# Performance work log

Hardware: AMD Instinct MI355X
Metric: run time of the kernel (lower is better)

Reference implementation:

```python
"""Hybrid streaming-encoder block (1 layer): Conformer-style macaron SwiGLU pair around a
Hymba-style parallel-head-group token mixer that combines RetNet multi-scale retention and
GLA gated linear attention, both in chunk-causal chunkwise-recurrent form (chunk = 64 frames).

Inputs:  x (BATCH, SEQ, D_MODEL) float32 plus per-layer parameters stacked on a leading DEPTH axis.
Output:  (BATCH, SEQ, D_MODEL).
"""
import jax, jax.numpy as jnp
from jax import lax
import numpy as np

D_MODEL = 1024
BATCH = 4
SEQ = 4096
DEPTH = 1

CHUNK = 64
RMS_EPS = 1e-6
ROPE_BASE = 10000.0
RET_HEADS = 4
RET_V = D_MODEL // 2
RET_QK = RET_V // 2
GLA_HEADS = 4
GLA_V = D_MODEL - RET_V
GLA_QK = GLA_V // 2
GLA_GATE_RANK = 16
GLA_GATE_NORM = 16.0
MIX_WIDTH = RET_V + GLA_V
IN_SIZES = (RET_QK, RET_QK, RET_V, RET_V, GLA_QK, GLA_QK, GLA_V, GLA_V, GLA_GATE_RANK)
IN_WIDTH = sum(IN_SIZES)
D_FF = ((8 * D_MODEL // 3 + 127) // 128) * 128


def rms_norm(x, g):
    xf = x.astype(jnp.float32)
    y = xf * lax.rsqrt(jnp.mean(xf * xf, axis=-1, keepdims=True) + RMS_EPS)
    return (y * g.astype(jnp.float32)).astype(x.dtype)


def swiglu(h, w_gate, w_up, w_down):
    return (jax.nn.silu(h @ w_gate) * (h @ w_up)) @ w_down


def split_heads(t, n_heads):
    b, t_len, w = t.shape
    return t.reshape(b, t_len, n_heads, w // n_heads).transpose(0, 2, 1, 3)


def merge_heads(t):
    b, h, t_len, d = t.shape
    return t.transpose(0, 2, 1, 3).reshape(b, t_len, h * d)


def rotary(t, pos):
    dk = t.shape[-1]
    half = dk // 2
    inv = ROPE_BASE ** (-jnp.arange(half, dtype=jnp.float32) * 2.0 / dk)
    ang = pos[:, None] * inv[None, :]
    cos, sin = jnp.cos(ang), jnp.sin(ang)
    t1, t2 = t[..., :half], t[..., half:]
    return jnp.concatenate([t1 * cos - t2 * sin, t1 * sin + t2 * cos], axis=-1)


def head_rms(o):
    return o * lax.rsqrt(jnp.mean(o * o, axis=-1, keepdims=True) + RMS_EPS)


def chunk_decay_attention(q, k, v, log_a):
    """Chunk-causal decayed linear attention.
    q, k: (B, H, T, dk); v: (B, H, T, dv); log_a: (b, H, T, dk or 1), log decay <= 0.
    Frame i reads key j of its own chunk with decay exp(-|Bc_i - Bc_j|) (product of the
    per-step decays between them) and all earlier chunks through the recurrent state
    S_t = diag(a_t) S_{t-1} + k_t^T v_t. Returns (B, H, T, dv) float32."""
    bsz, n_h, t_len, dk = q.shape
    n_chunks = t_len // CHUNK
    per_key = log_a.shape[-1] != 1
    qf, kf, vf = (z.astype(jnp.float32) for z in (q, k, v))
    la = log_a.astype(jnp.float32)

    def to_chunks(z):
        return z.reshape(z.shape[0], z.shape[1], n_chunks, CHUNK, z.shape[-1]).transpose(2, 0, 1, 3, 4)

    b_cum = jnp.cumsum(to_chunks(la), axis=3)
    xs = (to_chunks(qf), to_chunks(kf), to_chunks(vf), b_cum)

    def step(state, inp):
        q_c, k_c, v_c, b_c = inp
        decay = jnp.exp(-jnp.abs(b_c[..., :, None, :] - b_c[..., None, :, :]))
        if per_key:
            scores = jnp.einsum('bhik,bhjk,bhijk->bhij', q_c, k_c, decay)
        else:
            scores = jnp.einsum('bhik,bhjk->bhij', q_c, k_c) * decay[..., 0]
        out = (jnp.einsum('bhij,bhjv->bhiv', scores, v_c)
               + jnp.einsum('bhik,bhkv->bhiv', q_c * jnp.exp(b_c), state))
        b_last = b_c[..., -1:, :]
        state = (jnp.exp(b_last[..., 0, :])[..., None] * state
                 + jnp.einsum('bhjk,bhjv->bhkv', k_c * jnp.exp(b_last - b_c), v_c))
        return state, out

    s0 = jnp.zeros((bsz, n_h, dk, v.shape[-1]), jnp.float32)
    _, outs = lax.scan(step, s0, xs)
    return outs.transpose(1, 2, 0, 3, 4).reshape(bsz, n_h, t_len, v.shape[-1])


def hybrid_mixer(h, w_in, ret_norm_g, gla_w_a2, gla_b_a, gla_norm_g, w_out):
    t_len = h.shape[1]
    pos = jnp.arange(t_len, dtype=jnp.float32)
    proj = h @ w_in
    offsets = [int(o) for o in np.cumsum(IN_SIZES)[:-1]]
    (r_q, r_k, r_v, r_g, g_q, g_k, g_v, g_g, g_low) = jnp.split(proj, offsets, axis=-1)

    rdk = RET_QK // RET_HEADS
    rq = rotary(split_heads(r_q, RET_HEADS), pos)
    rk = rotary(split_heads(r_k, RET_HEADS), pos) * (rdk ** -0.5)
    rv = split_heads(r_v, RET_HEADS)
    log_gamma = jnp.log(1.0 - 2.0 ** (-5.0 - jnp.arange(RET_HEADS, dtype=jnp.float32)))
    ret_log_a = jnp.broadcast_to(log_gamma[None, :, None, None], (1, RET_HEADS, t_len, 1))
    o_ret = head_rms(chunk_decay_attention(rq, rk, rv, ret_log_a))
    o_ret = (merge_heads(o_ret) * ret_norm_g.astype(jnp.float32)).astype(h.dtype) * jax.nn.silu(r_g)

    gdk = GLA_QK // GLA_HEADS
    gq = split_heads(g_q, GLA_HEADS) * (gdk ** -0.5)
    gk = split_heads(g_k, GLA_HEADS)
    gv = split_heads(g_v, GLA_HEADS)
    gate_logit = (g_low @ gla_w_a2 + gla_b_a).astype(jnp.float32)
    gla_log_a = split_heads(jax.nn.log_sigmoid(gate_logit) / GLA_GATE_NORM, GLA_HEADS)
    o_gla = head_rms(chunk_decay_attention(gq, gk, gv, gla_log_a))
    o_gla = (merge_heads(o_gla) * gla_norm_g.astype(jnp.float32)).astype(h.dtype) * jax.nn.silu(g_g)

    return jnp.concatenate([o_ret, o_gla], axis=-1) @ w_out


def setup_inputs(seed: int = 0) -> dict:
    key = jax.random.key(seed)
    ks = jax.random.split(key, 20)
    f32 = jnp.float32

    def nrm(k, shape, fan_in):
        return jax.random.normal(k, shape, f32) * (fan_in ** -0.5)

    def gain(k, shape):
        return 1.0 + 0.02 * jax.random.normal(k, shape, f32)

    return {
        "x": jax.random.normal(ks[0], (BATCH, SEQ, D_MODEL), f32),
        "ffn1_norm_g": gain(ks[1], (DEPTH, D_MODEL)),
        "ffn1_w_gate": nrm(ks[2], (DEPTH, D_MODEL, D_FF), D_MODEL),
        "ffn1_w_up": nrm(ks[3], (DEPTH, D_MODEL, D_FF), D_MODEL),
        "ffn1_w_down": nrm(ks[4], (DEPTH, D_FF, D_MODEL), D_FF),
        "mix_norm_g": gain(ks[5], (DEPTH, D_MODEL)),
        "w_in": nrm(ks[6], (DEPTH, D_MODEL, IN_WIDTH), D_MODEL),
        "ret_norm_g": gain(ks[7], (DEPTH, RET_V)),
        "gla_w_a2": nrm(ks[8], (DEPTH, GLA_GATE_RANK, GLA_QK), GLA_GATE_RANK),
        "gla_b_a": 0.1 * jax.random.normal(ks[9], (DEPTH, GLA_QK), f32),
        "gla_norm_g": gain(ks[10], (DEPTH, GLA_V)),
        "w_out": nrm(ks[11], (DEPTH, MIX_WIDTH, D_MODEL), MIX_WIDTH),
        "ffn2_norm_g": gain(ks[12], (DEPTH, D_MODEL)),
        "ffn2_w_gate": nrm(ks[13], (DEPTH, D_MODEL, D_FF), D_MODEL),
        "ffn2_w_up": nrm(ks[14], (DEPTH, D_MODEL, D_FF), D_MODEL),
        "ffn2_w_down": nrm(ks[15], (DEPTH, D_FF, D_MODEL), D_FF),
        "final_norm_g": gain(ks[16], (D_MODEL,)),
    }


def reference(x, ffn1_norm_g, ffn1_w_gate, ffn1_w_up, ffn1_w_down, mix_norm_g, w_in,
              ret_norm_g, gla_w_a2, gla_b_a, gla_norm_g, w_out, ffn2_norm_g,
              ffn2_w_gate, ffn2_w_up, ffn2_w_down, final_norm_g):
    for l in range(DEPTH):
        x = x + 0.5 * swiglu(rms_norm(x, ffn1_norm_g[l]), ffn1_w_gate[l], ffn1_w_up[l], ffn1_w_down[l])
        x = x + hybrid_mixer(rms_norm(x, mix_norm_g[l]), w_in[l], ret_norm_g[l], gla_w_a2[l],
                             gla_b_a[l], gla_norm_g[l], w_out[l])
        x = x + 0.5 * swiglu(rms_norm(x, ffn2_norm_g[l]), ffn2_w_gate[l], ffn2_w_up[l], ffn2_w_down[l])
    return rms_norm(x, final_norm_g)
```

## Files before the change

### kernel.hip

```cpp
#include <hip/hip_runtime.h>
#include <cstdio>
#include <cstdint>
#include <hip/hip_cooperative_groups.h>
namespace pg8 {
#define PG8_LAS __attribute__((address_space(3)))
typedef unsigned short bf16_t;
typedef short bf16x8 __attribute__((ext_vector_type(8)));
typedef float f32x4 __attribute__((ext_vector_type(4)));
typedef unsigned u32x4 __attribute__((ext_vector_type(4)));
constexpr int BM = 256, BK = 64, HALF = 128, HTB = HALF * BK * 2  , STAGE_BYTES = 8 * HTB, NXCD = 8, WGM = 8;

__host__ __device__ __forceinline__ int lds_byte(int r, int c) { const int st = (r >> 4) * 2 + (c >> 5), rr = r & 15, cc = c & 31, ob = rr * 64 + cc * 2; return st * 1024 + (ob ^ (((ob >> 9) & 1) << 5)); }
__host__ __device__ __forceinline__ void stage_rc(int b, int& R, int& C) { const int st = b / 1024, sb = b % 1024, swz = sb ^ (((sb >> 9) & 1) << 5); R = (st >> 1) * 16 + swz / 64; C = (st & 1) * 32 + (swz % 64) / 2; }
__host__ __device__ __forceinline__ int perm32(int rho) { const int n = rho >> 4, i = rho & 15; return 8 * (i >> 2) + 4 * n + (i & 3); }

struct Unit { int pm, pn, ord; };
struct Gemm { const bf16_t* A; const bf16_t* Bt; int M, N, K; };

struct StaticOrder {
    int nM, nN, nwg, G, c;
    __host__ __device__ void init(int M, int N, int G_, int c_) { nM = M / BM; nN = N / BM; nwg = nM * nN; G = G_; c = c_; }
    __host__ __device__ bool next(int i, Unit& u) const {
        const long L = (long)i * G + c; if (L >= nwg) return false;
        int wgid = (int)L; { const int q = nwg / NXCD, r = nwg % NXCD, xcd = wgid % NXCD, off = wgid / NXCD; wgid = (xcd < r ? xcd * (q + 1) : r * (q + 1) + (xcd - r) * q) + off; }
// ... 127 lines not shown
            PG8_BAR; PG8_WAIT_L(0); PG8_MMA(1, 0, At, B0); PG8_BAR; PG8_SCHED;
            PG8_STAGE(PG8_SB(1, 1), b3 + hstep, voffB);
            PG8_WAIT_V(6); PG8_BAR; PG8_MMA(1, 1, At, B1); PG8_BAR;
            }
        }
        if constexpr (ALIGN_EPI) { if (wr == 0) PG8_BAR; }
        if constexpr (!Epi::AFTER_DRAIN) { E(acc, cur, wr, wc, fr, fq); S.done(cur); }
        if (!has_next) break;
#pragma unroll
        for (int a = 0; a < 2; ++a)
#pragma unroll
            for (int b = 0; b < 2; ++b)
#pragma unroll
                for (int m = 0; m < 4; ++m)
#pragma unroll
                    for (int n = 0; n < 2; ++n) acc[a][b][m][n] = (f32x4){0.f, 0.f, 0.f, 0.f};
        cur = nxt; cA = nA; cB = nB; ++ui;
        if constexpr (ALIGN_EPI) { if (wr == 1) PG8_BAR; }
    }
    PG8_WAIT_V(0);
    if constexpr (!ALIGN_EPI) { if (wr == 0) PG8_BAR; }
    PG8_BAR;
    if constexpr (Epi::AFTER_DRAIN) { E.fused(acc, cur, wr, wc, fr, fq, lds, wid, lane); S.done(cur); }
#undef PG8_SA
#undef PG8_SB
#undef PG8_STAGE
#undef PG8_LDA
#undef PG8_LDB
#undef PG8_MMA
#undef PG8_WAIT_V
#undef PG8_WAIT_L
#undef PG8_BAR
#undef PG8_SCHED
}
}

#ifndef PG8_SP2
#define PG8_SP2 true
#endif
#ifndef PG8_ALIGN
#define PG8_ALIGN true
#endif
namespace cg = cooperative_groups;
#define GAS __attribute__((address_space(1)))
#define LAS __attribute__((address_space(3)))
typedef unsigned short bf16;
typedef unsigned v4u __attribute__((ext_vector_type(4)));
typedef unsigned v2u __attribute__((ext_vector_type(2)));
typedef float f32x4 __attribute__((ext_vector_type(4)));
typedef float f32x2v __attribute__((ext_vector_type(2)));
typedef short bf16x8 __attribute__((ext_vector_type(8)));

constexpr int NWAVES = 8, NTHR = 512;
constexpr int BATCH = 4, T = 4096, D = 1024, M = BATCH * T, FF = 2816, NGU = 2 * FF, INW = 3088, LDP = 3328, CH = 64, NCH = T / CH;
constexpr int NUNITS = BATCH * 8 * NCH;
constexpr float RMS_EPS = 1e-6f;
constexpr size_t MiB = 1u << 20;
constexpr size_t WS_WGU1 = 0, WS_WD1 = 11 * MiB, WS_WIN = 33 * MiB / 2, WS_WOUT = 23 * MiB, WS_WGU2 = 25 * MiB, WS_WD2 = 36 * MiB;
constexpr size_t WS_TAB = 42 * MiB, WS_DEC = 43 * MiB, WS_H = 46 * MiB, WS_ST = WS_H, WS_PROJ = 78 * MiB, WS_ACT = WS_PROJ, WS_KV = 182 * MiB, WS_O = WS_KV, WS_END = 246 * MiB;
static_assert(WS_WD1 + (size_t)D * FF * 2 <= WS_WIN && WS_WIN + (size_t)LDP * D * 2 <= WS_WOUT && WS_WD2 + (size_t)D * FF * 2 <= WS_TAB, "ws map");
static_assert(WS_PROJ + (size_t)M * LDP * 2 <= WS_KV && WS_KV + (size_t)NUNITS * 8192 * 4 <= WS_END, "ws map");
constexpr size_t WS_CTL = 87 * MiB / 2, CTL_BYTES = 16384, WS_PART1 = 44 * MiB, WS_PART2 = 45 * MiB;
constexpr int LDS_BYTES = 147456, MISC_OFF = 131072 + 64;
constexpr int PB = 144;
constexpr int L_QP = 0, L_QM = 9216, L_KP = 18432, L_KM = 27648, L_QE = 36864, L_VT = 46080, L_PS = 64512, L_BS = 73728, L_LOW = 90368, L_TOT = 94464, L_RED = 96512, L_KDT = 0;

__device__ __forceinline__ unsigned pk2(float lo, float hi) { return pg8::cvt_pk_bf16(lo, hi); }
__device__ __forceinline__ float bf2f(unsigned h) { return __builtin_bit_cast(float, h << 16); }
__device__ __forceinline__ float bflo(unsigned w) { return __builtin_bit_cast(float, w << 16); }
__device__ __forceinline__ float bfhi(unsigned w) { return __builtin_bit_cast(float, w & 0xffff0000u); }
__device__ __forceinline__ float wave_sum(float v) {
#pragma unroll
    for (int o = 1; o < 64; o <<= 1) v += __shfl_xor(v, o);
    return v;
}
__device__ __forceinline__ float silu_f(float g) { return g * __builtin_amdgcn_rcpf(1.0f + __expf(-g)); }

#define XB_TMO      128
#define XB_XCNT(j)  (256  + 64 * (j))
#define XB_XSUB(j)  (1280 + 64 * (j))
#define XB_XGEN(j)  (2304 + 64 * (j))
#define XB_TOP      3328
#define XB_TOPGEN   3392
#define XCD_BAR_WORDS 3456
#define XB_SPIN_CAP (1u << 18)

__device__ __forceinline__ unsigned xb_ld(unsigned* p)              { return __hip_atomic_load(p, __ATOMIC_RELAXED, __HIP_MEMORY_SCOPE_AGENT); }
__device__ __forceinline__ unsigned xb_add(unsigned* p, unsigned v) { return __hip_atomic_fetch_add(p, v, __ATOMIC_RELAXED, __HIP_MEMORY_SCOPE_AGENT); }
__device__ __forceinline__ unsigned xb_xcc_id() { return (unsigned)__builtin_amdgcn_s_getreg((3 << 11) | 20) & 0xFu; }
#define XB_SPIN(cond, bar) do { unsigned _sp = 0; while (cond) { __builtin_amdgcn_s_sleep(1); \
    if ((++_sp & 255u) == 0u) { if (xb_ld(&(bar)[XB_TMO])) break; if (_sp > XB_SPIN_CAP) { atomicAdd(&(bar)[XB_TMO], 1u); break; } } } } while (0)

struct XcdBarrier {
    unsigned* bar; unsigned x;
    volatile LAS unsigned* st;
};

__device__ __forceinline__ XcdBarrier xcd_barrier_post(unsigned* bar, volatile LAS unsigned* st) {
    XcdBarrier b; b.bar = bar; b.x = xb_xcc_id(); b.st = st;
    if (threadIdx.x == 0) (void)xb_add(&bar[XB_XCNT(b.x)], 1u);
    return b;
}
__device__ __forceinline__ void xcd_barrier_complete(unsigned* bar, unsigned x, unsigned& nloc, unsigned& nx) {
    const unsigned G = gridDim.x * gridDim.y * gridDim.z;
    unsigned sum, cnt, mine, sp = 0u;
    for (;;) {
        sum = 0u; cnt = 0u; mine = 0u;
#pragma unroll
        for (unsigned j = 0; j < 16; ++j) { const unsigned c = xb_ld(&bar[XB_XCNT(j)]); sum += c; cnt += (c > 0u) ? 1u : 0u; mine = (j == x) ? c : mine; }
        if (sum == G) break;
        __builtin_amdgcn_s_sleep(1);
        if ((++sp & 255u) == 0u) { if (xb_ld(&bar[XB_TMO])) break; if (sp > XB_SPIN_CAP) { atomicAdd(&bar[XB_TMO], 1u); break; } }
    }
// ... 62 lines not shown
};
struct EpiProj {
    static constexpr bool PERM = true, AFTER_DRAIN = false;
    bf16* O; int ldc; const LAS float* rs;
    __device__ __forceinline__ void operator()(const pg8::f32x4 (&acc)[2][2][4][2], const pg8::Unit& u, int wr, int wc, int fr, int fq) const {
        const int row0 = u.pm * 256 + wr * 64 + fr, col0 = u.pn * 256 + wc * 32 + 8 * fq;
#pragma unroll
        for (int ai = 0; ai < 2; ++ai)
#pragma unroll
            for (int m = 0; m < 4; ++m) {
                const int row = row0 + ai * 128 + m * 16;
                const float r = rs[(u.ord < RS_UNITS ? u.ord : 0) * 256 + (row & 255)];
                bf16* rowp = O + (size_t)row * ldc + col0;
#pragma unroll
                for (int bj = 0; bj < 2; ++bj) { const pg8::f32x4 v0 = acc[ai][bj][m][0] * r, v1 = acc[ai][bj][m][1] * r;
                    v4u w; w.x = pk2(v0[0], v0[1]); w.y = pk2(v0[2], v0[3]); w.z = pk2(v1[0], v1[1]); w.w = pk2(v1[2], v1[3]);
                    *(v4u*)(rowp + bj * 128) = w; }
            }
    }
};
template <bool STATS, size_t XB_OFF, size_t PART_OFF> struct EpiResid {
    static constexpr bool PERM = false, AFTER_DRAIN = false;
    const float* base; float* out; unsigned char* wsb; float scale;
    __device__ __forceinline__ void operator()(const pg8::f32x4 (&acc)[2][2][4][2], const pg8::Unit& u, int wr, int wc, int fr, int fq) const {
        constexpr int ldc = D;
        const int col0 = u.pn * 256 + wc * 32 + 4 * fq;
        unsigned char* w = wsb; asm volatile("" : "+s"(w));
        bf16* const xb = (bf16*)(w + XB_OFF); float* const part = (float*)(w + PART_OFF);
#pragma unroll
        for (int ai = 0; ai < 2; ++ai)
#pragma unroll
            for (int m = 0; m < 4; ++m) {
                const int row = u.pm * 256 + ai * 128 + wr * 64 + m * 16 + fr;
                const size_t off = (size_t)row * ldc + col0;
                float ss = 0.f;
#pragma unroll
                for (int bj = 0; bj < 2; ++bj)
#pragma unroll
                    for (int n = 0; n < 2; ++n) {
                        const pg8::f32x4 bs = *(const pg8::f32x4*)(base + off + bj * 128 + n * 16);
                        const pg8::f32x4 o = bs + acc[ai][bj][m][n] * scale;
                        *(pg8::f32x4*)(out + off + bj * 128 + n * 16) = o;
                        if (STATS) { *(v2u*)(xb + off + bj * 128 + n * 16) = (v2u){pk2(o[0], o[1]), pk2(o[2], o[3])}; ss += (o[0] * o[0] + o[1] * o[1]) + (o[2] * o[2] + o[3] * o[3]); }
                    }
                if (STATS) { ss += __shfl_xor(ss, 16); ss += __shfl_xor(ss, 32); if (fq == 0) part[(size_t)row * 16 + u.pn * 4 + wc] = ss; }
                asm volatile("" ::: "memory");
            }
    }
};

__device__ __forceinline__ void transpose_item(const float* W, int K, int N, bf16* WT, int nblk, int mode, LAS float* scr, int item, int lane, const float* gk = nullptr) {
    const int kb = item / nblk, nb = item % nblk, k0 = 64 * kb, n0 = 32 * nb;
    const int nn = n0 + (lane & 31); const bool ok = nn < N;
#pragma unroll 8
    for (int i = 0; i < 32; ++i) { const int kk = 2 * i + (lane >> 5); scr[kk * 33 + (lane & 31)] = ok ? W[(size_t)(k0 + kk) * N + nn] * (gk ? gk[k0 + kk] : 1.0f) : 0.f; }
    asm volatile("s_waitcnt lgkmcnt(0)" ::: "memory");
    const int c = lane & 7;
    const int drow0 = mode == 0 ? n0 : (256 * (n0 >> 7) + (n0 & 127) + (mode == 2 ? 128 : 0));
#pragma unroll
    for (int j = 0; j < 4; ++j) { const int n = (lane >> 3) + 8 * j; const LAS float* s = scr + (8 * c) * 33 + n;
        v4u o; o.x = pk2(s[0 * 33], s[1 * 33]); o.y = pk2(s[2 * 33], s[3 * 33]); o.z = pk2(s[4 * 33], s[5 * 33]); o.w = pk2(s[6 * 33], s[7 * 33]);
        *(v4u*)(WT + (size_t)(drow0 + n) * K + k0 + 8 * c) = o; }
    asm volatile("s_waitcnt lgkmcnt(0)" ::: "memory");
}
__device__ __forceinline__ void norm_row_bf16(const float* xrow, const float* g, bf16* orow, int lane) {
    const f32x4* xr = (const f32x4*)xrow + lane; const f32x4* gr = (const f32x4*)g + lane;
    f32x4 v[4]; float s = 0.f;
#pragma unroll
    for (int j = 0; j < 4; ++j) { v[j] = xr[64 * j]; s += (v[j].x * v[j].x + v[j].y * v[j].y) + (v[j].z * v[j].z + v[j].w * v[j].w); }
    const float r = 1.0f / sqrtf(wave_sum(s) * (1.f / D) + RMS_EPS);
    v2u* o8 = (v2u*)orow + lane;
#pragma unroll
    for (int j = 0; j < 4; ++j) { const f32x4 gg = gr[64 * j]; v2u o; o.x = pk2(v[j].x * r * gg.x, v[j].y * r * gg.y); o.y = pk2(v[j].z * r * gg.z, v[j].w * r * gg.w); o8[64 * j] = o; }
}
__device__ __forceinline__ void norm_row_f32(float* xrow, const float* g, int lane) {
    f32x4* xr = (f32x4*)xrow + lane; const f32x4* gr = (const f32x4*)g + lane;
    f32x4 v[4]; float s = 0.f;
#pragma unroll
    for (int j = 0; j < 4; ++j) { v[j] = xr[64 * j]; s += (v[j].x * v[j].x + v[j].y * v[j].y) + (v[j].z * v[j].z + v[j].w * v[j].w); }
    const float r = 1.0f / sqrtf(wave_sum(s) * (1.f / D) + RMS_EPS);
#pragma unroll
    for (int j = 0; j < 4; ++j) { const f32x4 gg = gr[64 * j]; xr[64 * j] = (f32x4){v[j].x * r * gg.x, v[j].y * r * gg.y, v[j].z * r * gg.z, v[j].w * r * gg.w}; }
}

#define LBAR() do { asm volatile("s_waitcnt lgkmcnt(0)" ::: "memory"); __builtin_amdgcn_s_barrier(); asm volatile("" ::: "memory"); } while (0)
struct UnitInfo { int b, h8, n, h; bool gla; size_t m0; int qcol, kcol, vcol, gcol, ocol; };
__device__ __forceinline__ UnitInfo unit_info(int u) {
    UnitInfo I; I.n = u & 63; I.h8 = (u >> 6) & 7; I.b = u >> 9; I.gla = I.h8 >= 4; I.h = I.h8 & 3; I.m0 = (size_t)I.b * T + (size_t)I.n * CH;
    const int base = I.gla ? 1536 : 0;
    I.qcol = base + 64 * I.h; I.kcol = base + 256 + 64 * I.h; I.vcol = base + 512 + 128 * I.h; I.gcol = base + 1024 + 128 * I.h; I.ocol = (I.gla ? 512 : 0) + 128 * I.h;
    return I;
}
struct RawIn { unsigned low; v2u q0, q1, k0, k1; f32x4 t0, t1; v4u v0, v1; f32x4 wa0, wa1, wa2, wa3; float ba; };
template <bool NEED_Q>
__device__ __forceinline__ void attn_load(RawIn& R, int u, const bf16* proj, const float* tab, const float* w_a2, const float* b_a, int tid) {
    const UnitInfo I = unit_info(u);
    { const int j = tid >> 3, g = tid & 7; const bf16* rp = proj + (I.m0 + j) * LDP;
      R.low = *(const unsigned*)(rp + 3072 + 2 * g);
      R.k0 = *(const v2u*)(rp + I.kcol + 4 * g); R.k1 = *(const v2u*)(rp + I.kcol + 32 + 4 * g);
      if (NEED_Q) { R.q0 = *(const v2u*)(rp + I.qcol + 4 * g); R.q1 = *(const v2u*)(rp + I.qcol + 32 + 4 * g); }
      const float* tp = tab + ((size_t)(I.n * CH + j) * 32 + 4 * g) * 2; R.t0 = ((const f32x4*)tp)[0]; R.t1 = ((const f32x4*)tp)[1]; }
    { const int c = tid & 15, j = tid >> 4; R.v0 = *(const v4u*)(proj + (I.m0 + j) * LDP + I.vcol + 8 * c); R.v1 = *(const v4u*)(proj + (I.m0 + j + 32) * LDP + I.vcol + 8 * c); }
    { const int k = tid & 63; const float* wp = w_a2 + 64 * I.h + k;
      R.wa0 = (f32x4){wp[0], wp[256], wp[512], wp[768]}; R.wa1 = (f32x4){wp[1024], wp[1280], wp[1536], wp[1792]};
      R.wa2 = (f32x4){wp[2048], wp[2304], wp[2560], wp[2816]}; R.wa3 = (f32x4){wp[3072], wp[3328], wp[3584], wp[3840]}; R.ba = b_a[64 * I.h + k]; }
}
__device__ __forceinline__ void attn_compute_b(LAS unsigned char* lds, const UnitInfo& I, const RawIn& R, int tid) {
    LAS float* BS = (LAS float*)(lds + L_BS); LAS float* LOW = (LAS float*)(lds + L_LOW); LAS float* TOT = (LAS float*)(lds + L_TOT);
    const int k = tid & 63, w = tid >> 6;
    if (I.gla) {
        { const int j = tid >> 3, r = (tid & 7) * 2; LOW[j * 16 + r] = bflo(R.low); LOW[j * 16 + r + 1] = bfhi(R.low); }
        LBAR();
        float la[8]; float run = 0.f;
#pragma unroll
        for (int jj = 0; jj < 8; ++jj) {
            const LAS f32x4* lp = (const LAS f32x4*)(LOW + (8 * w + jj) * 16);
            const f32x4 l0 = lp[0], l1 = lp[1], l2 = lp[2], l3 = lp[3];
            float z = R.ba;
            z += l0.x * R.wa0.x + l0.y * R.wa0.y + l0.z * R.wa0.z + l0.w * R.wa0.w;
            z += l1.x * R.wa1.x + l1.y * R.wa1.y + l1.z * R.wa1.z + l1.w * R.wa1.w;
            z += l2.x * R.wa2.x + l2.y * R.wa2.y + l2.z * R.wa2.z + l2.w * R.wa2.w;
            z += l3.x * R.wa3.x + l3.y * R.wa3.y + l3.z * R.wa3.z + l3.w * R.wa3.w;
            const float ls = fminf(z, 0.f) - __logf(1.0f + __expf(-fabsf(z)));
            run += ls * 0.0625f; la[jj] = run;
        }
        TOT[w * 64 + k] = run;
        LBAR();
        float off = 0.f;
#pragma unroll
        for (int w2 = 0; w2 < 7; ++w2) off += (w2 < w) ? TOT[w2 * 64 + k] : 0.f;
#pragma unroll
        for (int jj = 0; jj < 8; ++jj) BS[(8 * w + jj) * 65 + k] = la[jj] + off;
    } else {
        const float lg = __logf(1.0f - exp2f(-5.0f - (float)I.h));
#pragma unroll
        for (int jj = 0; jj < 8; ++jj) BS[(8 * w + jj) * 65 + k] = (float)(8 * w + jj + 1) * lg;
    }
    LBAR();
}
__device__ __forceinline__ void unpack8(const v2u x, const v2u y, float (&lo)[4], float (&hi)[4]) {
    lo[0] = bflo(x.x); lo[1] = bfhi(x.x); lo[2] = bflo(x.y); lo[3] = bfhi(x.y);
    hi[0] = bflo(y.x); hi[1] = bfhi(y.x); hi[2] = bflo(y.y); hi[3] = bfhi(y.y);
}
__device__ __forceinline__ void rotary8(const f32x4 t0, const f32x4 t1, float (&lo)[4], float (&hi)[4]) {
    const float c[4] = {t0.x, t0.z, t1.x, t1.z}, s[4] = {t0.y, t0.w, t1.y, t1.w};
#pragma unroll
    for (int e = 0; e < 4; ++e) { const float a = lo[e], b = hi[e]; lo[e] = a * c[e] - b * s[e]; hi[e] = a * s[e] + b * c[e]; }
}
__device__ __forceinline__ int swz_off(int row, int col) { return row * PB + ((((col >> 3) ^ (row >> 3)) & 7) << 4) + (col & 7) * 2; }
__device__ __forceinline__ void stage_vt(LAS unsigned char* lds, const RawIn& R, int tid) {
    const int c = tid & 15;
#pragma unroll
    for (int p = 0; p < 2; ++p) {
        const int j = (tid >> 4) + 32 * p;
        const v4u x = p ? R.v1 : R.v0;
        const unsigned xs[4] = {x.x, x.y, x.z, x.w};
#pragma unroll
        for (int e = 0; e < 8; ++e) { const unsigned short val = (unsigned short)((xs[e >> 1] >> (16 * (e & 1))) & 0xffffu);
            *(LAS unsigned short*)(lds + L_VT + swz_off(8 * c + e, j)) = val; }
    }
}
__device__ __forceinline__ bf16x8 frag_plain(LAS unsigned char* base, int t16, int kk, int lane) { const int row = 16 * t16 + (lane & 15); return *(const LAS bf16x8*)(base + row * PB + (32 * kk + 8 * (lane >> 4)) * 2); }
__device__ __forceinline__ bf16x8 frag_swz(LAS unsigned char* base, int t16, int kk, int lane) { const int row = 16 * t16 + (lane & 15); const int jc = 4 * kk + (lane >> 4); return *(const LAS bf16x8*)(base + row * PB + (((jc ^ (row >> 3)) & 7) << 4)); }
#define MFMA16(X, Y, C) __builtin_amdgcn_mfma_f32_16x16x32_bf16((X), (Y), (C), 0, 0, 0)
// ... 64 lines not shown
            const float b0 = BS[j * 65 + c0], b1 = BS[j * 65 + c1], r0 = BS[32 * 65 + c0], r1 = BS[32 * 65 + c1];
            const float p0 = __expf(b0 - r0), m0 = __expf(r0 - b0), p1 = __expf(b1 - r1), m1 = __expf(r1 - b1), e0 = __expf(b0), e1 = __expf(b1);
            qp[e] = qlo[e] * p0; qm[e] = qlo[e] * m0; kp[e] = klo[e] * p0; km[e] = klo[e] * m0; qe[e] = qlo[e] * e0;
            qp[4 + e] = qhi[e] * p1; qm[4 + e] = qhi[e] * m1; kp[4 + e] = khi[e] * p1; km[4 + e] = khi[e] * m1; qe[4 + e] = qhi[e] * e1;
        }
        const int o0 = j * PB + 8 * g, o1 = o0 + 64;
#define ST8(OFF, A) do { *(LAS v2u*)(lds + (OFF) + o0) = (v2u){pk2(A[0], A[1]), pk2(A[2], A[3])}; *(LAS v2u*)(lds + (OFF) + o1) = (v2u){pk2(A[4], A[5]), pk2(A[6], A[7])}; } while (0)
        ST8(L_QP, qp); ST8(L_QM, qm); ST8(L_KP, kp); ST8(L_KM, km); ST8(L_QE, qe);
#undef ST8
    }
    stage_vt(lds, R, tid);
    LBAR();
    {
        const int jt = w & 3;
#pragma unroll
        for (int ii = 0; ii < 2; ++ii) {
            const int it = (w >> 2) * 2 + ii;
            f32x4 lo = {0.f, 0.f, 0.f, 0.f}, hi = {0.f, 0.f, 0.f, 0.f};
#pragma unroll
            for (int kk = 0; kk < 2; ++kk) { lo = MFMA16(frag_plain(lds + L_KM, jt, kk, lane), frag_plain(lds + L_QP, it, kk, lane), lo);
                                             hi = MFMA16(frag_plain(lds + L_KP, jt, kk, lane), frag_plain(lds + L_QM, it, kk, lane), hi); }
            const int i = 16 * it + (lane & 15), j0 = 16 * jt + 4 * (lane >> 4);
            float s[4];
#pragma unroll
            for (int e = 0; e < 4; ++e) s[e] = (j0 + e <= i) ? lo[e] : hi[e];
            *(LAS v2u*)(lds + L_PS + i * PB + j0 * 2) = (v2u){pk2(s[0], s[1]), pk2(s[2], s[3])};
        }
    }
    LBAR();
    {
        f32x4 acc[4];
#pragma unroll
        for (int a = 0; a < 4; ++a) acc[a] = (f32x4){0.f, 0.f, 0.f, 0.f};
#pragma unroll
        for (int kk = 0; kk < 2; ++kk) {
            const bf16x8 y1 = frag_plain(lds + L_PS, it_o, kk, lane), y2 = frag_plain(lds + L_QE, it_o, kk, lane);
#pragma unroll
            for (int a = 0; a < 4; ++a) { const int vt = 4 * vh + a;
                acc[a] = MFMA16(frag_swz(lds + L_VT, vt, kk, lane), y1, acc[a]);
                acc[a] = MFMA16(stf[kk][a], y2, acc[a]); }
        }
        float ss = 0.f;
#pragma unroll
        for (int a = 0; a < 4; ++a) ss += (acc[a].x * acc[a].x + acc[a].y * acc[a].y) + (acc[a].z * acc[a].z + acc[a].w * acc[a].w);
        ss += __shfl_xor(ss, 16); ss += __shfl_xor(ss, 32);
        if ((lane >> 4) == 0) RED[i_o * 2 + vh] = ss;
        LBAR();
        const float r = 1.0f / sqrtf((RED[i_o * 2] + RED[i_o * 2 + 1]) * (1.f / 128.f) + RMS_EPS);
        bf16* orow = O + (I.m0 + i_o) * D + I.ocol;
#pragma unroll
        for (int a = 0; a < 4; ++a) { const int v0 = 16 * (4 * vh + a) + 4 * (lane >> 4);
            const float o0 = acc[a].x * r * g4[a].x * silu_f(bflo(gv[a].x)), o1 = acc[a].y * r * g4[a].y * silu_f(bfhi(gv[a].x)), o2 = acc[a].z * r * g4[a].z * silu_f(bflo(gv[a].y)), o3 = acc[a].w * r * g4[a].w * silu_f(bfhi(gv[a].y));
            *(v2u*)(orow + v0) = (v2u){pk2(o0, o1), pk2(o2, o3)}; }
    }
}
struct Args { const float* in[17]; float* out; unsigned char* ws; int ph_lo, ph_hi; };
constexpr int N_PHASES = 11;
__global__ void __launch_bounds__(NTHR, 2) fwd_kernel(Args a) {
    extern __shared__ __attribute__((aligned(16))) unsigned char lds_raw[];
    LAS unsigned char* lds = (LAS unsigned char*)lds_raw;
    cg::grid_group grid = cg::this_grid();
    const int tid = threadIdx.x, lane = tid & 63, wave = __builtin_amdgcn_readfirstlane(tid >> 6);
    const int G = gridDim.x, bx = blockIdx.x;
    const int gw = bx * NWAVES + wave, NGW = G * NWAVES;
    const long gt = (long)bx * NTHR + tid, NGT = (long)G * NTHR;
    unsigned char* ws = a.ws;
    const float* x = a.in[0];
    const float *ffn1_g = a.in[1], *ffn1_wg = a.in[2], *ffn1_wu = a.in[3], *ffn1_wd = a.in[4], *mix_g = a.in[5], *w_in = a.in[6], *ret_ng = a.in[7], *w_a2 = a.in[8], *b_a = a.in[9],
                *gla_ng = a.in[10], *w_out = a.in[11], *ffn2_g = a.in[12], *ffn2_wg = a.in[13], *ffn2_wu = a.in[14], *ffn2_wd = a.in[15], *fin_g = a.in[16];
    float* out = a.out;
    bf16 *Wgu1 = (bf16*)(ws + WS_WGU1), *Wd1 = (bf16*)(ws + WS_WD1), *Win = (bf16*)(ws + WS_WIN), *Wout = (bf16*)(ws + WS_WOUT), *Wgu2 = (bf16*)(ws + WS_WGU2), *Wd2 = (bf16*)(ws + WS_WD2);
    float* TAB = (float*)(ws + WS_TAB); float* DEC = (float*)(ws + WS_DEC); bf16* H = (bf16*)(ws + WS_H); bf16* STb = (bf16*)(ws + WS_ST);
    bf16* PROJ = (bf16*)(ws + WS_PROJ); bf16* ACT = (bf16*)(ws + WS_ACT); float* KV = (float*)(ws + WS_KV); bf16* Ob = (bf16*)(ws + WS_O); float* PART1 = (float*)(ws + WS_PART1); float* PART2 = (float*)(ws + WS_PART2);
    const int lo = a.ph_lo, hi = a.ph_hi;
    if (tid < 16) ((LAS unsigned*)(lds + 131072))[tid + 0] = 0u;
    if (tid < 32) ((LAS unsigned*)(lds + 131072))[tid + 16] = 0u;
    __syncthreads();
    XcdBarrier bar = xcd_barrier_post((unsigned*)(ws + WS_CTL), (volatile LAS unsigned*)(lds + MISC_OFF));
    if (hi > 1000) grid.sync();
#define IN(k) (lo <= (k) && (k) < hi)
#define SEAM(k) do { if (IN(k) && IN((k) + 1)) xcd_barrier(bar); } while (0)

    if (IN(0)) {
        LAS float* scr = (LAS float*)(lds + wave * 16384);
        constexpr int I_G = (D / 64) * (FF / 32), I_D = (FF / 64) * (D / 32), I_IN = (D / 64) * 97, I_O = (D / 64) * (D / 32);
        constexpr int NITEMS = 6 * I_G + I_IN + I_O;
        static_assert(I_G == I_D, "items");
        for (int it = gw; it < NITEMS; it += NGW) {
            int r = it;
            if (r < I_G) { transpose_item(ffn1_wg, D, FF, Wgu1, FF / 32, 1, scr, r, lane); continue; } r -= I_G;
            if (r < I_G) { transpose_item(ffn1_wu, D, FF, Wgu1, FF / 32, 2, scr, r, lane); continue; } r -= I_G;
            if (r < I_D) { transpose_item(ffn1_wd, FF, D, Wd1, D / 32, 0, scr, r, lane); continue; } r -= I_D;
            if (r < I_G) { transpose_item(ffn2_wg, D, FF, Wgu2, FF / 32, 1, scr, r, lane, ffn2_g); continue; } r -= I_G;
            if (r < I_G) { transpose_item(ffn2_wu, D, FF, Wgu2, FF / 32, 2, scr, r, lane, ffn2_g); continue; } r -= I_G;
            if (r < I_D) { transpose_item(ffn2_wd, FF, D, Wd2, D / 32, 0, scr, r, lane); continue; } r -= I_D;
            if (r < I_IN) { transpose_item(w_in, D, INW, Win, 97, 0, scr, r, lane, mix_g); continue; } r -= I_IN;
            transpose_item(w_out, D, D, Wout, D / 32, 0, scr, r, lane);
        }
        { v4u* z = (v4u*)(Win + (size_t)3104 * D); const long nz = (long)(LDP - 3104) * D * 2 / 16; for (long i = gt; i < nz; i += NGT) z[i] = (v4u){0u, 0u, 0u, 0u}; }
        for (long i = gt; i < (long)T * 32; i += NGT) { const int pos = (int)(i >> 5), f = (int)(i & 31);
            const float inv = powf(10000.0f, -(float)f * (1.0f / 32.0f)); const float ang = (float)pos * inv;
            *(f32x2v*)(TAB + 2 * i) = (f32x2v){cosf(ang), sinf(ang)}; }
        for (int m = gw; m < M; m += NGW) norm_row_bf16(x + (size_t)m * D, ffn1_g, H + (size_t)m * D, lane);
    }
    SEAM(0);
    if (IN(1)) { pg8::Gemm g{H, Wgu1, M, NGU, D}; pg8::StaticOrder S; S.init(M, NGU, G, bx); EpiSwiGLU<false> E{ACT, FF, nullptr};
        pg8::gemm_phase<EpiSwiGLU<false>, pg8::StaticOrder, PG8_ALIGN, PG8_SP2>(lds, g, S, E); }
    SEAM(1);
    if (IN(2)) { pg8::Gemm g{ACT, Wd1, M, D, FF}; pg8::StaticOrder S; S.init(M, D, G, bx); typedef EpiResid<true, WS_H, WS_PART1> Ep; Ep E{x, out, ws, 0.5f};
        pg8::gemm_phase<Ep, pg8::StaticOrder, PG8_ALIGN, PG8_SP2>(lds, g, S, E); }
    SEAM(2);
    if (IN(3)) { pg8::Gemm g{H, Win, M, LDP, D}; pg8::StaticOrder S; S.init(M, LDP, G, bx); fill_rstd(lds, S, PART1, tid); EpiProj E{PROJ, LDP, (const LAS float*)(lds + RS_OFF)};
        pg8::gemm_phase<EpiProj, pg8::StaticOrder, PG8_ALIGN, PG8_SP2>(lds, g, S, E); }
    SEAM(3);
    if (IN(4) && bx < NUNITS) {
        RawIn cur; attn_load<false>(cur, bx, PROJ, TAB, w_a2, b_a, tid);
        __builtin_amdgcn_s_waitcnt(0x0F70);
        for (int u = bx; u < NUNITS; u += G) { RawIn nxt; attn_load<false>(nxt, (u + G < NUNITS) ? u + G : u, PROJ, TAB, w_a2, b_a, tid);
            attn_pass_a(lds, u, cur, KV, DEC, tid);
            __builtin_amdgcn_sched_barrier(0); __builtin_amdgcn_s_waitcnt(0x4F70); __builtin_amdgcn_sched_barrier(0); cur = nxt; }
    }
    SEAM(4);
    if (IN(5)) {
        for (long e2 = gt; e2 < (long)BATCH * 8 * 4096; e2 += NGT) {
            const int bh = (int)(e2 >> 12), el = (int)(e2 & 4095) * 2, k = el & 63;
            float r0 = 0.f, r1 = 0.f;
            for (int n0 = 0; n0 < NCH; n0 += 8) {
                f32x2v kv[8], dc[8];
#pragma unroll
                for (int q = 0; q < 8; ++q) { const size_t uu = (size_t)bh * 64 + n0 + q; kv[q] = *(const f32x2v*)(KV + uu * 8192 + el); dc[q] = *(const f32x2v*)(DEC + uu * 64 + k); }
#pragma unroll
                for (int q = 0; q < 8; ++q) { const size_t uu = (size_t)bh * 64 + n0 + q; *(unsigned*)(STb + uu * 8192 + el) = pk2(r0, r1); r0 = dc[q].x * r0 + kv[q].x; r1 = dc[q].y * r1 + kv[q].y; }
            }
        }
    }
    SEAM(5);
    if (IN(6) && bx < NUNITS) {
        RawIn cur; attn_load<true>(cur, bx, PROJ, TAB, w_a2, b_a, tid);
        __builtin_amdgcn_s_waitcnt(0x0F70);
        for (int u = bx; u < NUNITS; u += G) { RawIn nxt; attn_load<true>(nxt, (u + G < NUNITS) ? u + G : u, PROJ, TAB, w_a2, b_a, tid);
            attn_pass_c(lds, u, cur, PROJ, STb, ret_ng, gla_ng, Ob, tid);
            __builtin_amdgcn_sched_barrier(0); __builtin_amdgcn_s_waitcnt(0x0F74); __builtin_amdgcn_sched_barrier(0); cur = nxt; }
    }
    SEAM(6);
    if (IN(7)) { pg8::Gemm g{Ob, Wout, M, D, D}; pg8::StaticOrder S; S.init(M, D, G, bx); typedef EpiResid<true, WS_H, WS_PART2> Ep; Ep E{out, out, ws, 1.0f};
        pg8::gemm_phase<Ep, pg8::StaticOrder, PG8_ALIGN, PG8_SP2>(lds, g, S, E); }
    SEAM(7);
    if (IN(8)) { pg8::Gemm g{H, Wgu2, M, NGU, D}; pg8::StaticOrder S; S.init(M, NGU, G, bx); fill_rstd(lds, S, PART2, tid); EpiSwiGLU<true> E{ACT, FF, (const LAS float*)(lds + RS_OFF)};
        pg8::gemm_phase<EpiSwiGLU<true>, pg8::StaticOrder, PG8_ALIGN, PG8_SP2>(lds, g, S, E); }
    SEAM(8);
    if (IN(9)) { pg8::Gemm g{ACT, Wd2, M, D, FF}; pg8::StaticOrder S; S.init(M, D, G, bx); typedef EpiResid<false, 0, 0> Ep; Ep E{out, out, ws, 0.5f};
        pg8::gemm_phase<Ep, pg8::StaticOrder, PG8_ALIGN, PG8_SP2>(lds, g, S, E); }
    SEAM(9);
    if (IN(10)) { for (int m = gw; m < M; m += NGW) norm_row_f32(out + (size_t)m * D, fin_g, lane); }
#undef IN
#undef SEAM
}

#ifndef MK_N_LAUNCHES
#define MK_N_LAUNCHES 1
#endif
extern "C" void kernel_launch(void* const* d_in, const int* in_sizes, int n_in, void* d_out, int out_size, void* d_ws, size_t ws_size, hipStream_t stream) {
    static int grid = 0;
    if (grid == 0) {
        if (n_in != 17 || in_sizes[0] != M * D || out_size != M * D || ws_size < WS_END) { fprintf(stderr, "kernel_launch: unexpected shapes (n_in %d, in0 %d, out %d, ws %zu)\n", n_in, n_in > 0 ? in_sizes[0] : -1, out_size, ws_size); grid = -1; return; }
        int dev = 0, cus = 0, per_cu = 0;
        if (hipGetDevice(&dev) != hipSuccess || hipDeviceGetAttribute(&cus, hipDeviceAttributeMultiprocessorCount, dev) != hipSuccess) { grid = -1; return; }
        if (hipFuncSetAttribute((const void*)fwd_kernel, hipFuncAttributeMaxDynamicSharedMemorySize, LDS_BYTES) != hipSuccess) { fprintf(stderr, "kernel_launch: hipFuncSetAttribute failed\n"); grid = -1; return; }
        if (hipOccupancyMaxActiveBlocksPerMultiprocessor(&per_cu, (const void*)fwd_kernel, NTHR, LDS_BYTES) != hipSuccess || per_cu < 1) { fprintf(stderr, "kernel_launch: occupancy query says %d\n", per_cu); per_cu = 1; }
        (void)hipGetLastError();
        grid = cus * per_cu;
    }
    if (grid < 0) return;
    if (hipMemsetAsync((char*)d_ws + WS_CTL, 0, CTL_BYTES, stream) != hipSuccess) { fprintf(stderr, "kernel_launch: memset failed\n"); return; }
    Args a{};
    for (int i = 0; i < 17; ++i) a.in[i] = (const float*)d_in[i];
    a.out = (float*)d_out; a.ws = (unsigned char*)d_ws;
#if MK_N_LAUNCHES == 1
    a.ph_lo = 0; a.ph_hi = N_PHASES;
    void* args[] = {&a};
    hipError_t e = hipLaunchCooperativeKernel((const void*)fwd_kernel, dim3(grid), dim3(NTHR), args, LDS_BYTES, stream);
    if (e != hipSuccess) fprintf(stderr, "cooperative launch failed: %s (grid %d)\n", hipGetErrorString(e), grid);
#else
    for (int p = 0; p < N_PHASES; ++p) { a.ph_lo = p; a.ph_hi = p + 1; hipLaunchKernelGGL(fwd_kernel, dim3(grid), dim3(NTHR), LDS_BYTES, stream, a); }
#endif
}
```

Before: 974.4 us.

## Split low-rank gate projection out of padded input GEMM into small MFMA pass

The input projection GEMM previously ran over 3328 padded columns, of which only 16 past column 3072 held the low-rank gate projection. It now covers 3072 columns, and the 16-column gate projection is computed separately by a small MFMA routine that writes fp32 values read by the attention loaders. This drops the zero-padding fill and roughly a tile column of wasted GEMM work, and keeps those gate values in fp32 rather than bf16. It also batches the transpose loads into registers and normalizes two rows per wave in the first RMS norm, at the cost of an extra pass over H and some added syncs.

```diff
diff --git a/kernel.hip b/kernel.hip
--- a/kernel.hip
+++ b/kernel.hip
@@ -203,13 +203,13 @@
 typedef short bf16x8 __attribute__((ext_vector_type(8)));
 
 constexpr int NWAVES = 8, NTHR = 512;
-constexpr int BATCH = 4, T = 4096, D = 1024, M = BATCH * T, FF = 2816, NGU = 2 * FF, INW = 3088, LDP = 3328, CH = 64, NCH = T / CH;
+constexpr int BATCH = 4, T = 4096, D = 1024, M = BATCH * T, FF = 2816, NGU = 2 * FF, INW = 3088, LDP = 3072, WINROWS = 3328, CH = 64, NCH = T / CH;
 constexpr int NUNITS = BATCH * 8 * NCH;
 constexpr float RMS_EPS = 1e-6f;
 constexpr size_t MiB = 1u << 20;
 constexpr size_t WS_WGU1 = 0, WS_WD1 = 11 * MiB, WS_WIN = 33 * MiB / 2, WS_WOUT = 23 * MiB, WS_WGU2 = 25 * MiB, WS_WD2 = 36 * MiB;
-constexpr size_t WS_TAB = 42 * MiB, WS_DEC = 43 * MiB, WS_H = 46 * MiB, WS_ST = WS_H, WS_PROJ = 78 * MiB, WS_ACT = WS_PROJ, WS_KV = 182 * MiB, WS_O = WS_KV, WS_END = 246 * MiB;
-static_assert(WS_WD1 + (size_t)D * FF * 2 <= WS_WIN && WS_WIN + (size_t)LDP * D * 2 <= WS_WOUT && WS_WD2 + (size_t)D * FF * 2 <= WS_TAB, "ws map");
+constexpr size_t WS_TAB = 42 * MiB, WS_DEC = 43 * MiB, WS_H = 46 * MiB, WS_ST = WS_H, WS_PROJ = 78 * MiB, WS_ACT = WS_PROJ, WS_KV = 182 * MiB, WS_O = WS_KV, WS_LOWF = 246 * MiB, WS_END = 247 * MiB;
+static_assert(WS_WD1 + (size_t)D * FF * 2 <= WS_WIN && WS_WIN + (size_t)WINROWS * D * 2 <= WS_WOUT && WS_WD2 + (size_t)D * FF * 2 <= WS_TAB, "ws map");
 static_assert(WS_PROJ + (size_t)M * LDP * 2 <= WS_KV && WS_KV + (size_t)NUNITS * 8192 * 4 <= WS_END, "ws map");
 constexpr size_t WS_CTL = 87 * MiB / 2, CTL_BYTES = 16384, WS_PART1 = 44 * MiB, WS_PART2 = 45 * MiB;
 constexpr int LDS_BYTES = 147456, MISC_OFF = 131072 + 64;
@@ -378,8 +378,15 @@
 __device__ __forceinline__ void transpose_item(const float* W, int K, int N, bf16* WT, int nblk, int mode, LAS float* scr, int item, int lane, const float* gk = nullptr) {
     const int kb = item / nblk, nb = item % nblk, k0 = 64 * kb, n0 = 32 * nb;
     const int nn = n0 + (lane & 31); const bool ok = nn < N;
-#pragma unroll 8
-    for (int i = 0; i < 32; ++i) { const int kk = 2 * i + (lane >> 5); scr[kk * 33 + (lane & 31)] = ok ? W[(size_t)(k0 + kk) * N + nn] * (gk ? gk[k0 + kk] : 1.0f) : 0.f; }
+    float vals[32];
+#pragma unroll
+    for (int i = 0; i < 32; ++i) { const int kk = 2 * i + (lane >> 5); vals[i] = ok ? W[(size_t)(k0 + kk) * N + nn] : 0.f; }
+    if (gk) {
+#pragma unroll
+        for (int i = 0; i < 32; ++i) vals[i] *= gk[k0 + 2 * i + (lane >> 5)];
+    }
+#pragma unroll
+    for (int i = 0; i < 32; ++i) { const int kk = 2 * i + (lane >> 5); scr[kk * 33 + (lane & 31)] = vals[i]; }
     asm volatile("s_waitcnt lgkmcnt(0)" ::: "memory");
     const int c = lane & 7;
     const int drow0 = mode == 0 ? n0 : (256 * (n0 >> 7) + (n0 & 127) + (mode == 2 ? 128 : 0));
@@ -398,6 +405,20 @@
     v2u* o8 = (v2u*)orow + lane;
 #pragma unroll
     for (int j = 0; j < 4; ++j) { const f32x4 gg = gr[64 * j]; v2u o; o.x = pk2(v[j].x * r * gg.x, v[j].y * r * gg.y); o.y = pk2(v[j].z * r * gg.z, v[j].w * r * gg.w); o8[64 * j] = o; }
+}
+__device__ __forceinline__ void norm_row2_bf16(const float* xa, const float* xb_, const float* g, bf16* oa, bf16* ob, int lane) {
+    const f32x4* ra = (const f32x4*)xa + lane; const f32x4* rb = (const f32x4*)xb_ + lane; const f32x4* gr = (const f32x4*)g + lane;
+    f32x4 va[4], vb[4]; float sa = 0.f, sb = 0.f;
+#pragma unroll
+    for (int j = 0; j < 4; ++j) { va[j] = ra[64 * j]; vb[j] = rb[64 * j]; }
+#pragma unroll
+    for (int j = 0; j < 4; ++j) { sa += (va[j].x * va[j].x + va[j].y * va[j].y) + (va[j].z * va[j].z + va[j].w * va[j].w); sb += (vb[j].x * vb[j].x + vb[j].y * vb[j].y) + (vb[j].z * vb[j].z + vb[j].w * vb[j].w); }
+    const float qa = 1.0f / sqrtf(wave_sum(sa) * (1.f / D) + RMS_EPS), qb = 1.0f / sqrtf(wave_sum(sb) * (1.f / D) + RMS_EPS);
+    v2u* pa = (v2u*)oa + lane; v2u* pb = (v2u*)ob + lane;
+#pragma unroll
+    for (int j = 0; j < 4; ++j) { const f32x4 gg = gr[64 * j];
+        v2u o; o.x = pk2(va[j].x * qa * gg.x, va[j].y * qa * gg.y); o.y = pk2(va[j].z * qa * gg.z, va[j].w * qa * gg.w); pa[64 * j] = o;
+        v2u p; p.x = pk2(vb[j].x * qb * gg.x, vb[j].y * qb * gg.y); p.y = pk2(vb[j].z * qb * gg.z, vb[j].w * qb * gg.w); pb[64 * j] = p; }
 }
 __device__ __forceinline__ void norm_row_f32(float* xrow, const float* g, int lane) {
     f32x4* xr = (f32x4*)xrow + lane; const f32x4* gr = (const f32x4*)g + lane;
@@ -417,12 +438,12 @@
     I.qcol = base + 64 * I.h; I.kcol = base + 256 + 64 * I.h; I.vcol = base + 512 + 128 * I.h; I.gcol = base + 1024 + 128 * I.h; I.ocol = (I.gla ? 512 : 0) + 128 * I.h;
     return I;
 }
-struct RawIn { unsigned low; v2u q0, q1, k0, k1; f32x4 t0, t1; v4u v0, v1; f32x4 wa0, wa1, wa2, wa3; float ba; };
+struct RawIn { f32x2v low; v2u q0, q1, k0, k1; f32x4 t0, t1; v4u v0, v1; f32x4 wa0, wa1, wa2, wa3; float ba; };
 template <bool NEED_Q>
-__device__ __forceinline__ void attn_load(RawIn& R, int u, const bf16* proj, const float* tab, const float* w_a2, const float* b_a, int tid) {
+__device__ __forceinline__ void attn_load(RawIn& R, int u, const bf16* proj, const float* lowf, const float* tab, const float* w_a2, const float* b_a, int tid) {
     const UnitInfo I = unit_info(u);
     { const int j = tid >> 3, g = tid & 7; const bf16* rp = proj + (I.m0 + j) * LDP;
-      R.low = *(const unsigned*)(rp + 3072 + 2 * g);
+      R.low = *(const f32x2v*)(lowf + (I.m0 + j) * 16 + 2 * g);
       R.k0 = *(const v2u*)(rp + I.kcol + 4 * g); R.k1 = *(const v2u*)(rp + I.kcol + 32 + 4 * g);
       if (NEED_Q) { R.q0 = *(const v2u*)(rp + I.qcol + 4 * g); R.q1 = *(const v2u*)(rp + I.qcol + 32 + 4 * g); }
       const float* tp = tab + ((size_t)(I.n * CH + j) * 32 + 4 * g) * 2; R.t0 = ((const f32x4*)tp)[0]; R.t1 = ((const f32x4*)tp)[1]; }
@@ -435,7 +456,7 @@
     LAS float* BS = (LAS float*)(lds + L_BS); LAS float* LOW = (LAS float*)(lds + L_LOW); LAS float* TOT = (LAS float*)(lds + L_TOT);
     const int k = tid & 63, w = tid >> 6;
     if (I.gla) {
-        { const int j = tid >> 3, r = (tid & 7) * 2; LOW[j * 16 + r] = bflo(R.low); LOW[j * 16 + r + 1] = bfhi(R.low); }
+        { const int j = tid >> 3, r = (tid & 7) * 2; LOW[j * 16 + r] = R.low.x; LOW[j * 16 + r + 1] = R.low.y; }
         LBAR();
         float la[8]; float run = 0.f;
 #pragma unroll
@@ -606,6 +627,22 @@
         for (int a = 0; a < 4; ++a) { const int v0 = 16 * (4 * vh + a) + 4 * (lane >> 4);
             const float o0 = acc[a].x * r * g4[a].x * silu_f(bflo(gv[a].x)), o1 = acc[a].y * r * g4[a].y * silu_f(bfhi(gv[a].x)), o2 = acc[a].z * r * g4[a].z * silu_f(bflo(gv[a].y)), o3 = acc[a].w * r * g4[a].w * silu_f(bfhi(gv[a].y));
             *(v2u*)(orow + v0) = (v2u){pk2(o0, o1), pk2(o2, o3)}; }
+    }
+}
+__device__ __forceinline__ void low_proj(LAS unsigned char* lds, const bf16* Hx, const bf16* WlowT, const float* part, float* lowf, int bx, int G, int tid) {
+    const int lane = tid & 63, w = tid >> 6, rt = w & 3, kh = w >> 2;
+    LAS float* red = (LAS float*)lds;
+    for (int r0 = bx * 64; r0 < M; r0 += G * 64) {
+        const bf16* hp = Hx + (size_t)(r0 + 16 * rt + (lane & 15)) * D + 512 * kh + 8 * (lane >> 4);
+        const bf16* wp = WlowT + (size_t)(lane & 15) * D + 512 * kh + 8 * (lane >> 4);
+        f32x4 acc = {0.f, 0.f, 0.f, 0.f};
+#pragma unroll
+        for (int q = 0; q < 16; ++q) acc = MFMA16(*(const bf16x8*)(wp + 32 * q), *(const bf16x8*)(hp + 32 * q), acc);
+        if (kh == 1) *(LAS f32x4*)(red + (rt * 64 + lane) * 4) = acc;
+        __syncthreads();
+        if (kh == 0) { const f32x4 o = *(const LAS f32x4*)(red + (rt * 64 + lane) * 4); const int row = r0 + 16 * rt + (lane & 15); const float r = row_rstd(part, row);
+            *(f32x4*)(lowf + (size_t)row * 16 + 4 * (lane >> 4)) = (acc + o) * r; }
+        __syncthreads();
     }
 }
 struct Args { const float* in[17]; float* out; unsigned char* ws; int ph_lo, ph_hi; };
@@ -625,7 +662,7 @@
     float* out = a.out;
     bf16 *Wgu1 = (bf16*)(ws + WS_WGU1), *Wd1 = (bf16*)(ws + WS_WD1), *Win = (bf16*)(ws + WS_WIN), *Wout = (bf16*)(ws + WS_WOUT), *Wgu2 = (bf16*)(ws + WS_WGU2), *Wd2 = (bf16*)(ws + WS_WD2);
     float* TAB = (float*)(ws + WS_TAB); float* DEC = (float*)(ws + WS_DEC); bf16* H = (bf16*)(ws + WS_H); bf16* STb = (bf16*)(ws + WS_ST);
-    bf16* PROJ = (bf16*)(ws + WS_PROJ); bf16* ACT = (bf16*)(ws + WS_ACT); float* KV = (float*)(ws + WS_KV); bf16* Ob = (bf16*)(ws + WS_O); float* PART1 = (float*)(ws + WS_PART1); float* PART2 = (float*)(ws + WS_PART2);
+    bf16* PROJ = (bf16*)(ws + WS_PROJ); bf16* ACT = (bf16*)(ws + WS_ACT); float* KV = (float*)(ws + WS_KV); bf16* Ob = (bf16*)(ws + WS_O); float* LOWF = (float*)(ws + WS_LOWF); float* PART1 = (float*)(ws + WS_PART1); float* PART2 = (float*)(ws + WS_PART2);
     const int lo = a.ph_lo, hi = a.ph_hi;
     if (tid < 16) ((LAS unsigned*)(lds + 131072))[tid + 0] = 0u;
     if (tid < 32) ((LAS unsigned*)(lds + 131072))[tid + 16] = 0u;
@@ -651,11 +688,10 @@
             if (r < I_IN) { transpose_item(w_in, D, INW, Win, 97, 0, scr, r, lane, mix_g); continue; } r -= I_IN;
             transpose_item(w_out, D, D, Wout, D / 32, 0, scr, r, lane);
         }
-        { v4u* z = (v4u*)(Win + (size_t)3104 * D); const long nz = (long)(LDP - 3104) * D * 2 / 16; for (long i = gt; i < nz; i += NGT) z[i] = (v4u){0u, 0u, 0u, 0u}; }
         for (long i = gt; i < (long)T * 32; i += NGT) { const int pos = (int)(i >> 5), f = (int)(i & 31);
             const float inv = powf(10000.0f, -(float)f * (1.0f / 32.0f)); const float ang = (float)pos * inv;
             *(f32x2v*)(TAB + 2 * i) = (f32x2v){cosf(ang), sinf(ang)}; }
-        for (int m = gw; m < M; m += NGW) norm_row_bf16(x + (size_t)m * D, ffn1_g, H + (size_t)m * D, lane);
+        for (int m = gw; m < M; m += 2 * NGW) norm_row2_bf16(x + (size_t)m * D, x + (size_t)(m + NGW < M ? m + NGW : m) * D, ffn1_g, H + (size_t)m * D, H + (size_t)(m + NGW < M ? m + NGW : m) * D, lane);
     }
     SEAM(0);
     if (IN(1)) { pg8::Gemm g{H, Wgu1, M, NGU, D}; pg8::StaticOrder S; S.init(M, NGU, G, bx); EpiSwiGLU<false> E{ACT, FF, nullptr};
@@ -665,12 +701,13 @@
         pg8::gemm_phase<Ep, pg8::StaticOrder, PG8_ALIGN, PG8_SP2>(lds, g, S, E); }
     SEAM(2);
     if (IN(3)) { pg8::Gemm g{H, Win, M, LDP, D}; pg8::StaticOrder S; S.init(M, LDP, G, bx); fill_rstd(lds, S, PART1, tid); EpiProj E{PROJ, LDP, (const LAS float*)(lds + RS_OFF)};
-        pg8::gemm_phase<EpiProj, pg8::StaticOrder, PG8_ALIGN, PG8_SP2>(lds, g, S, E); }
+        pg8::gemm_phase<EpiProj, pg8::StaticOrder, PG8_ALIGN, PG8_SP2>(lds, g, S, E);
+        low_proj(lds, H, Win + (size_t)3072 * D, PART1, LOWF, bx, G, tid); }
     SEAM(3);
     if (IN(4) && bx < NUNITS) {
-        RawIn cur; attn_load<false>(cur, bx, PROJ, TAB, w_a2, b_a, tid);
+        RawIn cur; attn_load<false>(cur, bx, PROJ, LOWF, TAB, w_a2, b_a, tid);
         __builtin_amdgcn_s_waitcnt(0x0F70);
-        for (int u = bx; u < NUNITS; u += G) { RawIn nxt; attn_load<false>(nxt, (u + G < NUNITS) ? u + G : u, PROJ, TAB, w_a2, b_a, tid);
+        for (int u = bx; u < NUNITS; u += G) { RawIn nxt; attn_load<false>(nxt, (u + G < NUNITS) ? u + G : u, PROJ, LOWF, TAB, w_a2, b_a, tid);
             attn_pass_a(lds, u, cur, KV, DEC, tid);
             __builtin_amdgcn_sched_barrier(0); __builtin_amdgcn_s_waitcnt(0x4F70); __builtin_amdgcn_sched_barrier(0); cur = nxt; }
     }
@@ -690,9 +727,9 @@
     }
     SEAM(5);
     if (IN(6) && bx < NUNITS) {
-        RawIn cur; attn_load<true>(cur, bx, PROJ, TAB, w_a2, b_a, tid);
+        RawIn cur; attn_load<true>(cur, bx, PROJ, LOWF, TAB, w_a2, b_a, tid);
         __builtin_amdgcn_s_waitcnt(0x0F70);
-        for (int u = bx; u < NUNITS; u += G) { RawIn nxt; attn_load<true>(nxt, (u + G < NUNITS) ? u + G : u, PROJ, TAB, w_a2, b_a, tid);
+        for (int u = bx; u < NUNITS; u += G) { RawIn nxt; attn_load<true>(nxt, (u + G < NUNITS) ? u + G : u, PROJ, LOWF, TAB, w_a2, b_a, tid);
             attn_pass_c(lds, u, cur, PROJ, STb, ret_ng, gla_ng, Ob, tid);
             __builtin_amdgcn_sched_barrier(0); __builtin_amdgcn_s_waitcnt(0x0F74); __builtin_amdgcn_sched_barrier(0); cur = nxt; }
     }
```

New measurement: 911.1 us. -6.5%, faster.
